# Kernel tuning notes

Hardware: AMD Instinct MI355X
Metric: run time of the kernel (lower is better)

Reference implementation:

```python
"""Hybrid bidirectional encoder block: parallel RG-LRU and windowed GQA mixers with sigmoid-gated merge.

Inputs:
  x: (BATCH, SEQ, D_MODEL) float32 residual stream.
  Per-layer parameters are stacked on a leading DEPTH axis.
Output: (BATCH, SEQ, D_MODEL).

Per layer:
  xn = RMSNorm(x)
  [u, g_lru, q, k, v, z_gate] = xn @ W_in               (single combined input projection)
  Mixer A: u -> centred depthwise conv (width 4) -> forward RG-LRU + backward RG-LRU (separate
           gate/decay params), summed, times gelu(g_lru)
  Mixer B: windowed GQA (|t-s| <= 128) with bidirectional ALiBi and a learned per-head sink logit,
           computed over banded 128-query blocks
  merge:   y = sigmoid(z_A) * y_A + sigmoid(z_B) * y_B ; x = x + y @ W_out
  x = x + SwiGLU(RMSNorm(x))
Final RMSNorm.
"""
import jax, jax.numpy as jnp
from jax import lax

D_MODEL = 1024
BATCH = 2
SEQ = 8192
DEPTH = 1

LRU_WIDTH = D_MODEL
LRU_HEADS = 16
LRU_BLOCK = LRU_WIDTH // LRU_HEADS
CONV_WIDTH = 4
CONV_LEFT = 2
RGLRU_C = 8.0
N_DIR = 2
N_HEADS = 16
N_KV_HEADS = 4
HEAD_DIM = 64
GROUP = N_HEADS // N_KV_HEADS
WINDOW = 128
BLOCK = 128
D_FF = ((8 * D_MODEL // 3 + 255) // 256) * 256
N_BRANCH = 2
Q_W = N_HEADS * HEAD_DIM
KV_W = N_KV_HEADS * HEAD_DIM
IN_W = 2 * LRU_WIDTH + Q_W + 2 * KV_W + N_BRANCH * D_MODEL
EPS = 1e-6
NEG_INF = -1e30


def rmsnorm(x, g):
    xf = x.astype(jnp.float32)
    y = xf * lax.rsqrt(jnp.mean(xf * xf, axis=-1, keepdims=True) + EPS)
    return (y * g.astype(jnp.float32)).astype(x.dtype)


def centred_depthwise_conv(u, w, b):
    s = u.shape[1]
    up = jnp.pad(u, ((0, 0), (CONV_LEFT, CONV_WIDTH - 1 - CONV_LEFT), (0, 0)))
    out = up[:, 0:s] * w[0]
    for k in range(1, CONV_WIDTH):
        out = out + up[:, k:k + s] * w[k]
    return out + b


def _linear_combine(left, right):
    a1, b1 = left
    a2, b2 = right
    return a1 * a2, a2 * b1 + b2


def rg_lru(u, lam, wa, ba, wx, bx, reverse):
    bsz, s, c = u.shape
    ub = u.reshape(bsz, s, LRU_HEADS, LRU_BLOCK)
    r = jax.nn.sigmoid(jnp.einsum("bshi,hij->bshj", ub, wa.astype(jnp.float32)).reshape(bsz, s, c) + ba.astype(jnp.float32))
    i = jax.nn.sigmoid(jnp.einsum("bshi,hij->bshj", ub, wx.astype(jnp.float32)).reshape(bsz, s, c) + bx.astype(jnp.float32))
    log_a = -RGLRU_C * r * jax.nn.softplus(-lam.astype(jnp.float32))
    a = jnp.exp(log_a)
    beta = jnp.sqrt(jnp.maximum(-jnp.expm1(2.0 * log_a), 0.0))
    _, h = lax.associative_scan(_linear_combine, (a, beta * (i * u)), axis=1, reverse=reverse)
    return h


def banded_alibi_sink_attention(q, k, v, sink):
    bsz, s = q.shape[0], q.shape[1]
    nb = s // BLOCK
    qb = (q.astype(jnp.float32) * (HEAD_DIM ** -0.5)).reshape(bsz, nb, BLOCK, N_KV_HEADS, GROUP, HEAD_DIM)

    def key_blocks(t):
        tp = jnp.pad(t.astype(jnp.float32), ((0, 0), (BLOCK, BLOCK), (0, 0), (0, 0)))
        tp = tp.reshape(bsz, nb + 2, BLOCK, N_KV_HEADS, HEAD_DIM)
        return jnp.concatenate([tp[:, j:j + nb] for j in range(3)], axis=2)

    kb = key_blocks(k)
    vb = key_blocks(v)
    scores = jnp.einsum("bnqkgd,bnskd->bnkgqs", qb, kb)

    q_loc = jnp.arange(BLOCK)
    k_loc = jnp.arange(3 * BLOCK)
    dist = q_loc[:, None] + BLOCK - k_loc[None, :]
    kpos = jnp.arange(nb)[:, None] * BLOCK - BLOCK + k_loc[None, :]
    valid = (jnp.abs(dist) <= WINDOW)[None] & ((kpos >= 0) & (kpos < s))[:, None, :]

    slopes = jnp.exp2(-8.0 * (jnp.arange(N_HEADS, dtype=jnp.float32) + 1.0) / N_HEADS)
    alibi = -slopes.reshape(N_KV_HEADS, GROUP, 1, 1) * jnp.abs(dist).astype(jnp.float32)
    scores = jnp.where(valid[None, :, None, None], scores + alibi, NEG_INF)

    sink_l = sink.astype(jnp.float32).reshape(1, 1, N_KV_HEADS, GROUP, 1, 1)
    m = jnp.maximum(jnp.max(scores, axis=-1, keepdims=True), sink_l)
    p = jnp.exp(scores - m)
    denom = jnp.sum(p, axis=-1, keepdims=True) + jnp.exp(sink_l - m)
    o = jnp.einsum("bnkgqs,bnskd->bnqkgd", p / denom, vb)
    return o.reshape(bsz, s, Q_W)


def setup_inputs(seed: int = 0) -> dict:
    key = jax.random.key(seed)
    ks = jax.random.split(key, 20)
    f32 = jnp.float32
    x = jax.random.normal(ks[0], (BATCH, SEQ, D_MODEL), f32)
    norm_mix_g = 1.0 + 0.05 * jax.random.normal(ks[1], (DEPTH, D_MODEL), f32)
    w_in = jax.random.normal(ks[2], (DEPTH, D_MODEL, IN_W), f32) * D_MODEL ** -0.5
    b_gate = 0.01 * jax.random.normal(ks[3], (DEPTH, N_BRANCH * D_MODEL), f32)
    conv_w = jax.random.normal(ks[4], (DEPTH, CONV_WIDTH, LRU_WIDTH), f32) * CONV_WIDTH ** -0.5
    conv_b = 0.01 * jax.random.normal(ks[5], (DEPTH, LRU_WIDTH), f32)
    u = jax.random.uniform(ks[6], (DEPTH, N_DIR, LRU_WIDTH), f32, minval=0.9, maxval=0.999)
    p = u ** (1.0 / RGLRU_C)
    lru_lambda = jnp.log(p) - jnp.log1p(-p)
    lru_wa = jax.random.normal(ks[7], (DEPTH, N_DIR, LRU_HEADS, LRU_BLOCK, LRU_BLOCK), f32) * LRU_BLOCK ** -0.5
    lru_ba = 0.01 * jax.random.normal(ks[8], (DEPTH, N_DIR, LRU_WIDTH), f32)
    lru_wx = jax.random.normal(ks[9], (DEPTH, N_DIR, LRU_HEADS, LRU_BLOCK, LRU_BLOCK), f32) * LRU_BLOCK ** -0.5
    lru_bx = 0.01 * jax.random.normal(ks[10], (DEPTH, N_DIR, LRU_WIDTH), f32)
    attn_sink = 0.5 * jax.random.normal(ks[11], (DEPTH, N_HEADS), f32)
    w_out = jax.random.normal(ks[12], (DEPTH, D_MODEL, D_MODEL), f32) * D_MODEL ** -0.5
    norm_ffn_g = 1.0 + 0.05 * jax.random.normal(ks[13], (DEPTH, D_MODEL), f32)
    w_ffn_in = jax.random.normal(ks[14], (DEPTH, D_MODEL, 2 * D_FF), f32) * D_MODEL ** -0.5
    w_ffn_out = jax.random.normal(ks[15], (DEPTH, D_FF, D_MODEL), f32) * D_FF ** -0.5
    norm_final_g = 1.0 + 0.05 * jax.random.normal(ks[16], (D_MODEL,), f32)
    return {"x": x, "norm_mix_g": norm_mix_g, "w_in": w_in, "b_gate": b_gate,
            "conv_w": conv_w, "conv_b": conv_b, "lru_lambda": lru_lambda,
            "lru_wa": lru_wa, "lru_ba": lru_ba, "lru_wx": lru_wx, "lru_bx": lru_bx,
            "attn_sink": attn_sink, "w_out": w_out, "norm_ffn_g": norm_ffn_g,
            "w_ffn_in": w_ffn_in, "w_ffn_out": w_ffn_out, "norm_final_g": norm_final_g}


def reference(x, norm_mix_g, w_in, b_gate, conv_w, conv_b, lru_lambda, lru_wa, lru_ba,
              lru_wx, lru_bx, attn_sink, w_out, norm_ffn_g, w_ffn_in, w_ffn_out, norm_final_g):
    bsz, s, _ = x.shape
    splits = [LRU_WIDTH, 2 * LRU_WIDTH, 2 * LRU_WIDTH + Q_W, 2 * LRU_WIDTH + Q_W + KV_W,
              2 * LRU_WIDTH + Q_W + 2 * KV_W]
    for l in range(DEPTH):
        xn = rmsnorm(x, norm_mix_g[l])
        proj = xn @ w_in[l]
        u, g_lru, q, k, v, z = jnp.split(proj, splits, axis=-1)

        uc = centred_depthwise_conv(u, conv_w[l], conv_b[l]).astype(jnp.float32)
        h_fwd = rg_lru(uc, lru_lambda[l, 0], lru_wa[l, 0], lru_ba[l, 0], lru_wx[l, 0], lru_bx[l, 0], False)
        h_bwd = rg_lru(uc, lru_lambda[l, 1], lru_wa[l, 1], lru_ba[l, 1], lru_wx[l, 1], lru_bx[l, 1], True)
        y_a = ((h_fwd + h_bwd) * jax.nn.gelu(g_lru.astype(jnp.float32))).astype(x.dtype)

        y_b = banded_alibi_sink_attention(
            q.reshape(bsz, s, N_HEADS, HEAD_DIM),
            k.reshape(bsz, s, N_KV_HEADS, HEAD_DIM),
            v.reshape(bsz, s, N_KV_HEADS, HEAD_DIM),
            attn_sink[l]).astype(x.dtype)

        gates = jax.nn.sigmoid(z + b_gate[l]).reshape(bsz, s, N_BRANCH, D_MODEL)
        merged = gates[:, :, 0] * y_a + gates[:, :, 1] * y_b
        x = x + merged @ w_out[l]

        xn2 = rmsnorm(x, norm_ffn_g[l])
        gu = xn2 @ w_ffn_in[l]
        ff_gate, ff_up = jnp.split(gu, [D_FF], axis=-1)
        x = x + (jax.nn.silu(ff_gate) * ff_up) @ w_ffn_out[l]
    return rmsnorm(x, norm_final_g)
```

## Files before the change

### kernel.hip

```cpp
#include <hip/hip_runtime.h>
#include <hip/hip_cooperative_groups.h>
#include <cstdio>
#include <cstdint>
namespace cg = cooperative_groups;
namespace pg8 {
#define PG8_LAS __attribute__((address_space(3)))
typedef unsigned short bf16_t;
typedef short bf16x8 __attribute__((ext_vector_type(8)));
typedef float f32x4 __attribute__((ext_vector_type(4)));
typedef unsigned u32x4 __attribute__((ext_vector_type(4)));
constexpr int BM = 256, BK = 64, HALF = 128, HTB = HALF * BK * 2  , STAGE_BYTES = 8 * HTB, NXCD = 8, WGM = 8;

__host__ __device__ __forceinline__ int lds_byte(int r, int c) { const int st = (r >> 4) * 2 + (c >> 5), rr = r & 15, cc = c & 31, ob = rr * 64 + cc * 2; return st * 1024 + (ob ^ (((ob >> 9) & 1) << 5)); }
__host__ __device__ __forceinline__ void stage_rc(int b, int& R, int& C) { const int st = b / 1024, sb = b % 1024, swz = sb ^ (((sb >> 9) & 1) << 5); R = (st >> 1) * 16 + swz / 64; C = (st & 1) * 32 + (swz % 64) / 2; }
__host__ __device__ __forceinline__ int perm32(int rho) { const int n = rho >> 4, i = rho & 15; return 8 * (i >> 2) + 4 * n + (i & 3); }

struct Unit { int pm, pn; };
struct Gemm { const bf16_t* A; const bf16_t* Bt; int M, N, K; };

struct StaticOrder {
    int nM, nN, nwg, G, c;
    __host__ __device__ void init(int M, int N, int G_, int c_) { nM = M / BM; nN = N / BM; nwg = nM * nN; G = G_; c = c_; }
    __host__ __device__ bool next(int i, Unit& u) const {
        const long L = (long)i * G + c; if (L >= nwg) return false;
// ... 235 lines not shown
#define XB_TMO      128
#define XB_XCNT(j)  (256  + 64 * (j))
#define XB_XSUB(j)  (1280 + 64 * (j))
#define XB_XGEN(j)  (2304 + 64 * (j))
#define XB_TOP      3328
#define XB_TOPGEN   3392
#define XCD_BAR_WORDS 3456
#define XB_SPIN_CAP (1u << 18)

__device__ __forceinline__ unsigned xb_ld(unsigned* p)              { return __hip_atomic_load(p, __ATOMIC_RELAXED, __HIP_MEMORY_SCOPE_AGENT); }
__device__ __forceinline__ unsigned xb_add(unsigned* p, unsigned v) { return __hip_atomic_fetch_add(p, v, __ATOMIC_RELAXED, __HIP_MEMORY_SCOPE_AGENT); }
__device__ __forceinline__ unsigned xb_xcc_id() { return (unsigned)__builtin_amdgcn_s_getreg((3 << 11) | 20) & 0xFu; }
#define XB_SPIN(cond, bar) do { unsigned _sp = 0; while (cond) { __builtin_amdgcn_s_sleep(1); \
    if ((++_sp & 255u) == 0u) { if (xb_ld(&(bar)[XB_TMO])) break; if (_sp > XB_SPIN_CAP) { atomicAdd(&(bar)[XB_TMO], 1u); break; } } } } while (0)

struct XcdBarrier {
    unsigned* bar; unsigned x;
    volatile LAS unsigned* st;
};

__device__ __forceinline__ XcdBarrier xcd_barrier_post(unsigned* bar, volatile LAS unsigned* st) {
    XcdBarrier b; b.bar = bar; b.x = xb_xcc_id(); b.st = st;
    if (threadIdx.x == 0) (void)xb_add(&bar[XB_XCNT(b.x)], 1u);
    return b;
}
__device__ __forceinline__ void xcd_barrier_complete(unsigned* bar, unsigned x, unsigned& nloc, unsigned& nx) {
    const unsigned G = gridDim.x * gridDim.y * gridDim.z;
    unsigned sum, cnt, mine, sp = 0u;
    for (;;) {
        sum = 0u; cnt = 0u; mine = 0u;
#pragma unroll
        for (unsigned j = 0; j < 16; ++j) { const unsigned c = xb_ld(&bar[XB_XCNT(j)]); sum += c; cnt += (c > 0u) ? 1u : 0u; mine = (j == x) ? c : mine; }
        if (sum == G) break;
        __builtin_amdgcn_s_sleep(1);
        if ((++sp & 255u) == 0u) { if (xb_ld(&bar[XB_TMO])) break; if (sp > XB_SPIN_CAP) { atomicAdd(&bar[XB_TMO], 1u); break; } }
    }
    nloc = mine > 0u ? mine : 1u; nx = cnt > 0u ? cnt : 1u;
}

__device__ __forceinline__ void xcd_barrier(const XcdBarrier& b) {
    asm volatile("s_waitcnt vmcnt(0)" ::: "memory");
    __syncthreads();
    if (threadIdx.x == 0) {
        unsigned* bar = b.bar;
        __builtin_amdgcn_s_waitcnt(0);
        unsigned nloc = b.st[0], nx = b.st[1];
        if (nloc == 0u) { xcd_barrier_complete(bar, b.x, nloc, nx); b.st[0] = nloc; b.st[1] = nx; }
        const unsigned old = xb_add(&bar[XB_XSUB(b.x)], 1u);
        const unsigned gen = old / nloc;
        if (old + 1u == (gen + 1u) * nloc) {
            __builtin_amdgcn_fence(__ATOMIC_RELEASE, "agent");
            asm volatile("s_waitcnt vmcnt(0)" ::: "memory");
            const unsigned og = xb_add(&bar[XB_TOP], 1u);
            const unsigned tg = og / nx;
            if (og + 1u == (tg + 1u) * nx) xb_add(&bar[XB_TOPGEN], 1u);
            else XB_SPIN(xb_ld(&bar[XB_TOPGEN]) == tg, bar);
            __builtin_amdgcn_fence(__ATOMIC_ACQUIRE, "agent");
            xb_add(&bar[XB_XGEN(b.x)], 1u);
            asm volatile("s_waitcnt vmcnt(0)" ::: "memory");
        } else {
            XB_SPIN(xb_ld(&bar[XB_XGEN(b.x)]) == gen, bar);
            __builtin_amdgcn_fence(__ATOMIC_ACQUIRE, "agent");
            asm volatile("s_waitcnt vmcnt(0)" ::: "memory");
        }
    }
    __syncthreads();
}

template <int MODE>
__device__ __forceinline__ void transpose_item(const float* W, int K, int N, const float* gk, bf16* WT, LAS float* scr, int item, int lane) {
    const int nblk = N / 32, kb = item / nblk, nb = item % nblk, k0 = 64 * kb, n0 = 32 * nb;
#pragma unroll 8
    for (int i = 0; i < 32; ++i) { const int kk = 2 * i + (lane >> 5); float w = W[(size_t)(k0 + kk) * N + n0 + (lane & 31)]; if (gk) w *= gk[k0 + kk]; scr[kk * 33 + (lane & 31)] = w; }
    asm volatile("s_waitcnt lgkmcnt(0)" ::: "memory");
    const int c = lane & 7;
#pragma unroll
    for (int j = 0; j < 4; ++j) { const int n = (lane >> 3) + 8 * j; const LAS float* s = scr + (8 * c) * 33 + n;
        u32x4 o; o.x = pkbf(s[0 * 33], s[1 * 33]); o.y = pkbf(s[2 * 33], s[3 * 33]); o.z = pkbf(s[4 * 33], s[5 * 33]); o.w = pkbf(s[6 * 33], s[7 * 33]);
        const int nn = n0 + n; int drow = nn;
        if (MODE == 1) drow = (nn < DFF) ? ((nn >> 7) * 256 + (nn & 127)) : (((nn - DFF) >> 7) * 256 + 128 + ((nn - DFF) & 127));
        *(u32x4*)(WT + (size_t)drow * K + k0 + 8 * c) = o; }
    asm volatile("s_waitcnt lgkmcnt(0)" ::: "memory");
}

constexpr int KS_OFF = 0, KS_PITCH = 144, VTS_OFF = 320 * KS_PITCH, VTS_PITCH = 656;
__device__ __forceinline__ int crow(int r, int hi) { return (r & 3) + 8 * (r >> 2) + 4 * hi; }
__device__ __forceinline__ void attn_unit(LAS unsigned char* lds, bf16* proj, const bf16* vt, const float* sink, int b, int g, int qb, int tid) {
    const int lane = tid & 63, wave = __builtin_amdgcn_readfirstlane(tid >> 6), r32 = lane & 31, hi = lane >> 5;
    const int q0 = 64 * qb, kb = q0 - 128; const size_t rowbase = (size_t)b * S_;
    for (int id = tid; id < 2560; id += NTHR) { const int kr = id >> 3, c = id & 7, s = kb + kr; u32x4 v = {0u, 0u, 0u, 0u};
        if (s >= 0 && s < S_) v = *(const u32x4*)(proj + (rowbase + s) * INW + 3072 + 64 * g + 8 * c);
        *(LAS u32x4*)(lds + KS_OFF + kr * KS_PITCH + c * 16) = v; }
    for (int id = tid; id < 2560; id += NTHR) { const int d = id / 40, c = id - 40 * d, s = kb + 8 * c; u32x4 v = {0u, 0u, 0u, 0u};
        if (s >= 0 && s < S_) v = *(const u32x4*)(vt + (size_t)((b * 4 + g) * 64 + d) * S_ + s);
        *(LAS u32x4*)(lds + VTS_OFF + d * VTS_PITCH + c * 16) = v; }
    const int hh = 4 * g + (wave >> 1), qh = wave & 1, t = q0 + 32 * qh + r32;
    bf16* qp = proj + (rowbase + t) * INW + 2048 + 64 * hh;
    bf16x8 qf[4];
#pragma unroll
    for (int ds = 0; ds < 4; ++ds) qf[ds] = *(const bf16x8*)(qp + 16 * ds + 8 * hi);
    const float slope2 = exp2f(-0.5f * (float)(hh + 1)) * LOG2E, sink2 = sink[hh] * LOG2E;
    __syncthreads();
    float m = sink2, l = (hi == 0) ? 1.f : 0.f;
    f32x16 o0, o1;
#pragma unroll
    for (int i = 0; i < 16; ++i) { o0[i] = 0.f; o1[i] = 0.f; }
    for (int j = 0; j < 9; ++j) {
        const int kt = 32 * qh + 32 * j;
        f32x16 p;
#pragma unroll
        for (int i = 0; i < 16; ++i) p[i] = 0.f;
#pragma unroll
        for (int ds = 0; ds < 4; ++ds) { const bf16x8 kf = *(const LAS bf16x8*)(lds + KS_OFF + (kt + r32) * KS_PITCH + 32 * ds + 16 * hi);
            p = __builtin_amdgcn_mfma_f32_32x32x16_bf16(kf, qf[ds], p, 0, 0, 0); }
        float mx = -1e30f;
#pragma unroll
        for (int i = 0; i < 16; ++i) { const int kk = crow(i, hi), dist = r32 + 128 - 32 * j - kk, sa = kb + kt + kk;
            const bool valid = (dist <= 128) && (dist >= -128) && (sa >= 0) && (sa < S_);
            const float sc = valid ? (p[i] - slope2 * fabsf((float)dist)) : -1e30f; p[i] = sc; mx = fmaxf(mx, sc); }
        mx = fmaxf(mx, __shfl_xor(mx, 32));
        const float mnew = fmaxf(m, mx), alpha = ex2(m - mnew); m = mnew;
        float rs = 0.f;
#pragma unroll
        for (int i = 0; i < 16; ++i) { p[i] = ex2(p[i] - mnew); rs += p[i]; }
        l = l * alpha + rs;
#pragma unroll
        for (int i = 0; i < 16; ++i) { o0[i] *= alpha; o1[i] *= alpha; }
        u32x4 w0, w1;
        w0.x = pkbf(p[0], p[1]); w0.y = pkbf(p[2], p[3]); w0.z = pkbf(p[4], p[5]); w0.w = pkbf(p[6], p[7]);
        w1.x = pkbf(p[8], p[9]); w1.y = pkbf(p[10], p[11]); w1.z = pkbf(p[12], p[13]); w1.w = pkbf(p[14], p[15]);
        const bf16x8 pb0 = __builtin_bit_cast(bf16x8, w0), pb1 = __builtin_bit_cast(bf16x8, w1);
#pragma unroll
        for (int s = 0; s < 2; ++s) {
            const LAS unsigned char* vp = lds + VTS_OFF + r32 * VTS_PITCH + 2 * (kt + 16 * s + 4 * hi);
            u32x2 a0 = *(const LAS u32x2*)(vp), a1 = *(const LAS u32x2*)(vp + 16);
            u32x2 c0 = *(const LAS u32x2*)(vp + 32 * VTS_PITCH), c1 = *(const LAS u32x2*)(vp + 32 * VTS_PITCH + 16);
            u32x4 va = {a0.x, a0.y, a1.x, a1.y}, vc = {c0.x, c0.y, c1.x, c1.y};
            o0 = __builtin_amdgcn_mfma_f32_32x32x16_bf16(__builtin_bit_cast(bf16x8, va), s == 0 ? pb0 : pb1, o0, 0, 0, 0);
            o1 = __builtin_amdgcn_mfma_f32_32x32x16_bf16(__builtin_bit_cast(bf16x8, vc), s == 0 ? pb0 : pb1, o1, 0, 0, 0);
        }
    }
    l += __shfl_xor(l, 32);
    const float inv = 1.f / l;
#pragma unroll
    for (int g4 = 0; g4 < 4; ++g4) {
        u32x2 w; w.x = pkbf(o0[4 * g4] * inv, o0[4 * g4 + 1] * inv); w.y = pkbf(o0[4 * g4 + 2] * inv, o0[4 * g4 + 3] * inv);
        *(u32x2*)(qp + 8 * g4 + 4 * hi) = w;
        u32x2 w2; w2.x = pkbf(o1[4 * g4] * inv, o1[4 * g4 + 1] * inv); w2.y = pkbf(o1[4 * g4 + 2] * inv, o1[4 * g4 + 3] * inv);
        *(u32x2*)(qp + 32 + 8 * g4 + 4 * hi) = w2;
    }
    __syncthreads();
}

constexpr int SU_OFF = 0, SUCB_OFF = 16896, SUCB_PITCH = 144, SUCF_OFF = 35328, SAGG_OFF = 68608, SCAR_OFF = 76800;
template <bool PASS2>
__device__ __forceinline__ void scan_unit(LAS unsigned char* lds, const bf16* proj, const bf16* wg, const float* conv_w, const float* conv_b, const float* lam, const float* lba, const float* lbx,
                                          const float* b_gate, f32x4* cagg, bf16* merged, int b, int j, int h, int jl, int tid) {
    const int lane = tid & 63, wave = __builtin_amdgcn_readfirstlane(tid >> 6), cg_ = wave & 3, th = wave >> 2, c16 = lane & 15, q = lane >> 4;
    const int t0 = j * 128; const size_t rowbase = (size_t)b * S_;
    for (int id = tid; id < 131 * 8; id += NTHR) { const int rr = id >> 3, c = id & 7, t = t0 - 2 + rr; u32x4 v = {0u, 0u, 0u, 0u};
        if (t >= 0 && t < S_) v = *(const u32x4*)(proj + (rowbase + t) * INW + 64 * h + 8 * c);
        *(LAS u32x4*)(lds + SU_OFF + rr * 128 + c * 16) = v; }
    u32x4 pg[2], pza[2], pzb[2], pyb[2];
    if (PASS2) {
#pragma unroll
        for (int k = 0; k < 2; ++k) { const int id = tid + NTHR * k, tl = id >> 3, c8 = id & 7; const bf16* rp = proj + (rowbase + t0 + tl) * INW + 64 * h + 8 * c8;
            pg[k] = *(const u32x4*)(rp + 1024); pyb[k] = *(const u32x4*)(rp + 2048); pza[k] = *(const u32x4*)(rp + 3584); pzb[k] = *(const u32x4*)(rp + 4608); }
    }
    __syncthreads();
    { const int cp = tid & 31, tg = tid >> 5, ch0 = 64 * h + 2 * cp;
      float w0[4], w1[4];
#pragma unroll
      for (int k = 0; k < 4; ++k) { w0[k] = conv_w[k * 1024 + ch0]; w1[k] = conv_w[k * 1024 + ch0 + 1]; }
      const float bb0 = conv_b[ch0], bb1 = conv_b[ch0 + 1];
      float u0[11], u1[11];
#pragma unroll
      for (int r = 0; r < 11; ++r) { const unsigned w_ = *(const LAS unsigned*)(lds + SU_OFF + (8 * tg + r) * 128 + 4 * cp); u0[r] = bflo(w_); u1[r] = bfhi(w_); }
#pragma unroll
      for (int tt = 0; tt < 8; ++tt) { const float o0 = bb0 + w0[0] * u0[tt] + w0[1] * u0[tt + 1] + w0[2] * u0[tt + 2] + w0[3] * u0[tt + 3];
          const float o1 = bb1 + w1[0] * u1[tt] + w1[1] * u1[tt + 1] + w1[2] * u1[tt + 2] + w1[3] * u1[tt + 3]; const int tl = 8 * tg + tt;
          *(LAS unsigned*)(lds + SUCB_OFF + tl * SUCB_PITCH + 4 * cp) = pkbf(o0, o1);
          LAS float* f = (LAS float*)(lds + SUCF_OFF) + tl * 65 + 2 * cp; f[0] = o0; f[1] = o1; } }
    __syncthreads();
    f32x4 acc[4][4];
#pragma unroll
    for (int mt = 0; mt < 4; ++mt)
#pragma unroll
        for (int n = 0; n < 4; ++n) acc[mt][n] = (f32x4){0.f, 0.f, 0.f, 0.f};
    { bf16x8 bfr[4][2];
#pragma unroll
      for (int n = 0; n < 4; ++n)
#pragma unroll
          for (int ks = 0; ks < 2; ++ks) bfr[n][ks] = *(const bf16x8*)(wg + (size_t)(((((h * 4 + cg_) * 4 + n) * 2 + ks) * 64 + lane)) * 8);
#pragma unroll
      for (int mt = 0; mt < 4; ++mt)
#pragma unroll
          for (int ks = 0; ks < 2; ++ks) { const int trow = 64 * th + 16 * (c16 >> 2) + 4 * mt + (c16 & 3);
              const bf16x8 af = *(const LAS bf16x8*)(lds + SUCB_OFF + trow * SUCB_PITCH + (32 * ks + 8 * q) * 2);
#pragma unroll
              for (int n = 0; n < 4; ++n) acc[mt][n] = __builtin_amdgcn_mfma_f32_16x16x32_bf16(af, bfr[n][ks], acc[mt][n], 0, 0, 0); } }
    const int ch = 16 * cg_ + c16, gch = 64 * h + ch;
    float ba_[2], bx_[2], sp8[2];
#pragma unroll
    for (int d = 0; d < 2; ++d) { ba_[d] = lba[d * 1024 + gch]; bx_[d] = lbx[d * 1024 + gch]; const float z = -lam[d * 1024 + gch]; sp8[d] = 8.f * (fmaxf(z, 0.f) + log1pf(expf(-fabsf(z)))); }
    { const LAS float* ucf = (const LAS float*)(lds + SUCF_OFF) + (64 * th + 16 * q) * 65 + ch;
#pragma unroll
      for (int mt = 0; mt < 4; ++mt)
#pragma unroll
          for (int i = 0; i < 4; ++i) { const float uc = ucf[(4 * mt + i) * 65];
#pragma unroll
              for (int d = 0; d < 2; ++d) { const float r = sigm(acc[mt][2 * d][i] + ba_[d]), ig = sigm(acc[mt][2 * d + 1][i] + bx_[d]);
                  const float la = -r * sp8[d], a = ex2(la * LOG2E), x2 = 2.f * la;
                  const float em = (x2 > -0.1f) ? (-x2 * (1.f + x2 * (0.5f + x2 * (0.16666667f + x2 * 0.041666668f)))) : (1.f - a * a);
                  acc[mt][2 * d][i] = a; acc[mt][2 * d + 1][i] = sqrtf(fmaxf(em, 0.f)) * ig * uc; } } }
    float Af = 1.f, Hf = 0.f, Ab = 1.f, Hb = 0.f;
#pragma unroll
    for (int k = 0; k < 16; ++k) { const float a = acc[k >> 2][0][k & 3]; Hf = a * Hf + acc[k >> 2][1][k & 3]; Af *= a; }
#pragma unroll
    for (int k = 15; k >= 0; --k) { const float a = acc[k >> 2][2][k & 3]; Hb = a * Hb + acc[k >> 2][3][k & 3]; Ab *= a; }
    const int s = 4 * th + q;
    LAS f32x4* AG = (LAS f32x4*)(lds + SAGG_OFF);
    AG[s * 64 + ch] = (f32x4){Af, Hf, Ab, Hb};
    __syncthreads();
    if (!PASS2) {
        if (tid < 64) { float A = 1.f, H = 0.f, A2 = 1.f, H2 = 0.f;
#pragma unroll
            for (int sp = 0; sp < 8; ++sp) { const f32x4 v = AG[sp * 64 + tid]; H = v[0] * H + v[1]; A *= v[0]; }
#pragma unroll
            for (int sp = 7; sp >= 0; --sp) { const f32x4 v = AG[sp * 64 + tid]; H2 = v[2] * H2 + v[3]; A2 *= v[2]; }
            cagg[(size_t)(b * 64 + j) * 1024 + 64 * h + tid] = (f32x4){A, H, A2, H2}; }
    } else {
        const LAS float* car = (const LAS float*)(lds + SCAR_OFF) + jl * 128;
        float cf = car[ch], cb = car[64 + ch];
#pragma unroll
        for (int sp = 0; sp < 8; ++sp) { const f32x4 v = AG[sp * 64 + ch]; if (sp < s) cf = v[0] * cf + v[1]; }
#pragma unroll
        for (int sp = 7; sp >= 0; --sp) { const f32x4 v = AG[sp * 64 + ch]; if (sp > s) cb = v[2] * cb + v[3]; }
        float y[16];
        { float H = cf;
#pragma unroll
          for (int k = 0; k < 16; ++k) { H = acc[k >> 2][0][k & 3] * H + acc[k >> 2][1][k & 3]; y[k] = H; }
          H = cb;
#pragma unroll
          for (int k = 15; k >= 0; --k) { H = acc[k >> 2][2][k & 3] * H + acc[k >> 2][3][k & 3]; y[k] += H; } }
        { LAS float* sy = (LAS float*)(lds + SUCF_OFF) + (64 * th + 16 * q) * 65 + ch;
#pragma unroll
          for (int k = 0; k < 16; ++k) sy[k * 65] = y[k]; }
        __syncthreads();
        const int c8 = tid & 7;
        float bgA[8], bgB[8];
#pragma unroll
        for (int e = 0; e < 8; ++e) { bgA[e] = b_gate[64 * h + 8 * c8 + e]; bgB[e] = b_gate[1024 + 64 * h + 8 * c8 + e]; }
#pragma unroll
        for (int k = 0; k < 2; ++k) { const int id = tid + NTHR * k, tl = id >> 3; const LAS float* sy = (const LAS float*)(lds + SUCF_OFF) + tl * 65 + 8 * c8;
            float mv[8];
#pragma unroll
            for (int e2 = 0; e2 < 4; ++e2) {
                const unsigned gw = pg[k][e2], zaw = pza[k][e2], zbw = pzb[k][e2], ybw = pyb[k][e2];
#pragma unroll
                for (int hf = 0; hf < 2; ++hf) { const int e = 2 * e2 + hf;
                    const float gg = hf ? bfhi(gw) : bflo(gw), za = hf ? bfhi(zaw) : bflo(zaw), zb = hf ? bfhi(zbw) : bflo(zbw), yb = hf ? bfhi(ybw) : bflo(ybw);
                    const float zz = 0.7978845608028654f * (gg + 0.044715f * gg * gg * gg);
                    const float ya = sy[e] * gg * sigm(2.f * zz);
                    mv[e] = sigm(za + bgA[e]) * ya + sigm(zb + bgB[e]) * yb; } }
            u32x4 w; w.x = pkbf(mv[0], mv[1]); w.y = pkbf(mv[2], mv[3]); w.z = pkbf(mv[4], mv[5]); w.w = pkbf(mv[6], mv[7]);
            *(u32x4*)(merged + (rowbase + t0 + tl) * 1024 + 64 * h + 8 * c8) = w; }
    }
}

struct Params { const float* in[17]; float* out; unsigned char* ws; int ph_lo, ph_hi; };
enum { I_X = 0, I_GMIX, I_WIN, I_BGATE, I_CONVW, I_CONVB, I_LAM, I_WA, I_BA, I_WX, I_BX, I_SINK, I_WOUT, I_GFFN, I_WFFI, I_WFFO, I_GFIN };

__global__ void __launch_bounds__(NTHR, 2) fwd_kernel(Params P) {
    extern __shared__ __attribute__((aligned(16))) unsigned char lds_raw[];
    LAS unsigned char* lds = (LAS unsigned char*)lds_raw;
    const int tid = threadIdx.x, lane = tid & 63, wave = __builtin_amdgcn_readfirstlane(tid >> 6);
    const int G = gridDim.x, blk = blockIdx.x;
    unsigned char* ws = P.ws;
    bf16* Win_t = (bf16*)(ws + WS_WIN); bf16* Wffi_t = (bf16*)(ws + WS_WFFI); bf16* Wout_t = (bf16*)(ws + WS_WOUT); bf16* Wffo_t = (bf16*)(ws + WS_WFFO); bf16* WG = (bf16*)(ws + WS_WG);
    float* ss0 = (float*)(ws + WS_SS); float* ss1 = ss0 + M_; float* ss2 = ss1 + M_;
    f32x4* cagg = (f32x4*)(ws + WS_CAGG); bf16* VT = (bf16*)(ws + WS_VT); bf16* XB = (bf16*)(ws + WS_XB); bf16* MERGED = XB;
    bf16* PROJ = (bf16*)(ws + WS_PROJ); bf16* X1B = (bf16*)(ws + WS_X1B); bf16* HB = (bf16*)(ws + WS_H);
    const int lo = P.ph_lo, hi = P.ph_hi;
    volatile LAS unsigned* bst = (volatile LAS unsigned*)(lds + 131072 + 64);
    if (tid < 2) bst[tid] = 0u;
    __syncthreads();
    XcdBarrier bar = xcd_barrier_post((unsigned*)(ws + WS_BAR), bst);
    if (hi - lo > 1) cg::this_grid().sync();
#define IN(k) (lo <= (k) && (k) < hi)
#define SEAM(k) do { if (IN(k) && IN((k) + 1)) xcd_barrier(bar); } while (0)

    if (IN(0)) {
        LAS float* scr = (LAS float*)(lds + wave * 16384);
        const int gw = blk * NWAVES + wave, NGW = G * NWAVES;
        constexpr int I_A = (D_ / 64) * (INW / 32), I_B = I_A, I_C = (D_ / 64) * (D_ / 32), I_D = (DFF / 64) * (D_ / 32), NITEMS = I_A + I_B + I_C + I_D;
        for (int it = gw; it < NITEMS; it += NGW) {
            int r = it;
            if (r < I_A) { transpose_item<0>(P.in[I_WIN], D_, INW, P.in[I_GMIX], Win_t, scr, r, lane); continue; } r -= I_A;
            if (r < I_B) { transpose_item<1>(P.in[I_WFFI], D_, INW, P.in[I_GFFN], Wffi_t, scr, r, lane); continue; } r -= I_B;
            if (r < I_C) { transpose_item<0>(P.in[I_WOUT], D_, D_, nullptr, Wout_t, scr, r, lane); continue; } r -= I_C;
            transpose_item<0>(P.in[I_WFFO], DFF, D_, nullptr, Wffo_t, scr, r, lane);
        }
        for (int m = gw; m < M_; m += NGW) { const f32x4* xr = (const f32x4*)(P.in[I_X] + (size_t)m * D_) + lane; f32x4 v[4]; float s = 0.f;
#pragma unroll
            for (int jx = 0; jx < 4; ++jx) { v[jx] = xr[64 * jx]; s += (v[jx][0] * v[jx][0] + v[jx][1] * v[jx][1]) + (v[jx][2] * v[jx][2] + v[jx][3] * v[jx][3]); }
            s = wave_sum(s); if (lane == 0) ss0[m] = s;
            u32x2* o8 = (u32x2*)(XB + (size_t)m * D_) + lane;
#pragma unroll
            for (int jx = 0; jx < 4; ++jx) { u32x2 w; w.x = pkbf(v[jx][0], v[jx][1]); w.y = pkbf(v[jx][2], v[jx][3]); o8[64 * jx] = w; } }
        for (int i = blk * NTHR + tid; i < 2 * M_; i += G * NTHR) ss1[i] = 0.f;
        for (int f = blk * NTHR + tid; f < 16 * 4 * 4 * 2 * 64; f += G * NTHR) { const int ln = f & 63, ks = (f >> 6) & 1, n = (f >> 7) & 3, cgx = (f >> 9) & 3, hh = f >> 11;
            const float* src = ((n & 1) ? P.in[I_WX] : P.in[I_WA]) + (size_t)(((n >> 1) * 16 + hh) * 64) * 64; const int col = 16 * cgx + (ln & 15), k0 = 32 * ks + 8 * (ln >> 4);
            u32x4 w; w.x = pkbf(src[(k0 + 0) * 64 + col], src[(k0 + 1) * 64 + col]); w.y = pkbf(src[(k0 + 2) * 64 + col], src[(k0 + 3) * 64 + col]);
            w.z = pkbf(src[(k0 + 4) * 64 + col], src[(k0 + 5) * 64 + col]); w.w = pkbf(src[(k0 + 6) * 64 + col], src[(k0 + 7) * 64 + col]);
            *(u32x4*)(WG + (size_t)f * 8) = w; }
    }
    SEAM(0);
    if (IN(1)) {
        pg8::Gemm g{XB, Win_t, M_, INW, D_}; pg8::StaticOrder S; S.init(M_, INW, G, blk);
        pg8::EpiProj E{PROJ, VT, ss0, QSCALE};
        pg8::gemm_phase<pg8::EpiProj, pg8::StaticOrder, true, true>(lds, g, S, E);
    }
    SEAM(1);
    if (IN(2)) {
        for (int u = blk; u < 1024; u += G) { const int g = u & 3, rest = u >> 2; attn_unit(lds, PROJ, VT, P.in[I_SINK], rest >> 7, g, rest & 127, tid); }
        for (int u = blk; u < 2048; u += G) { const int h = u & 15, rest = u >> 4;
            scan_unit<false>(lds, PROJ, WG, P.in[I_CONVW], P.in[I_CONVB], P.in[I_LAM], P.in[I_BA], P.in[I_BX], P.in[I_BGATE], cagg, MERGED, rest >> 6, rest & 63, h, 0, tid); }
    }
    SEAM(2);
    if (IN(3)) {
        for (int rr = blk; rr < 256; rr += G) { const int b = rr >> 7, h = (rr >> 3) & 15, run = rr & 7, j0 = 8 * run;
            __syncthreads();
            if (wave == 0) { float H = 0.f; LAS float* car = (LAS float*)(lds + SCAR_OFF);
#pragma unroll 8
                for (int jj = 0; jj < j0 + 8; ++jj) { if (jj >= j0) car[(jj - j0) * 128 + lane] = H; const f32x4 v = cagg[(size_t)(b * 64 + jj) * 1024 + 64 * h + lane]; H = v[0] * H + v[1]; } }
            if (wave == 1) { float H = 0.f; LAS float* car = (LAS float*)(lds + SCAR_OFF);
#pragma unroll 8
                for (int jj = 63; jj >= j0; --jj) { if (jj < j0 + 8) car[(jj - j0) * 128 + 64 + lane] = H; const f32x4 v = cagg[(size_t)(b * 64 + jj) * 1024 + 64 * h + lane]; H = v[2] * H + v[3]; } }
            for (int jl = 0; jl < 8; ++jl)
                scan_unit<true>(lds, PROJ, WG, P.in[I_CONVW], P.in[I_CONVB], P.in[I_LAM], P.in[I_BA], P.in[I_BX], P.in[I_BGATE], cagg, MERGED, b, j0 + jl, h, jl, tid);
        }
    }
    SEAM(3);
    if (IN(4)) {
        pg8::Gemm g{MERGED, Wout_t, M_, D_, D_}; pg8::StaticOrder S; S.init(M_, D_, G, blk);
        pg8::EpiResid E{P.in[I_X], P.out, X1B, ss1};
        pg8::gemm_phase<pg8::EpiResid, pg8::StaticOrder, true, true>(lds, g, S, E);
    }
    SEAM(4);
    if (IN(5)) {
        pg8::Gemm g{X1B, Wffi_t, M_, INW, D_}; pg8::StaticOrder S; S.init(M_, INW, G, blk);
        pg8::EpiSwiGLU E{HB, ss1};
        pg8::gemm_phase<pg8::EpiSwiGLU, pg8::StaticOrder, true, true>(lds, g, S, E);
    }
    SEAM(5);
    if (IN(6)) {
        pg8::Gemm g{HB, Wffo_t, M_, D_, DFF}; pg8::StaticOrder S; S.init(M_, D_, G, blk);
        pg8::EpiResid E{P.out, P.out, nullptr, ss2};
        pg8::gemm_phase<pg8::EpiResid, pg8::StaticOrder, true, true>(lds, g, S, E);
    }
    SEAM(6);
    if (IN(7)) {
        const int gw = blk * NWAVES + wave, NGW = G * NWAVES;
        f32x4 gf[4];
#pragma unroll
        for (int jx = 0; jx < 4; ++jx) gf[jx] = ((const f32x4*)P.in[I_GFIN])[lane + 64 * jx];
        for (int m = gw; m < M_; m += NGW) { f32x4* xr = (f32x4*)(P.out + (size_t)m * D_) + lane; const float rs = rsqrtf(ss2[m] * (1.0f / 1024.0f) + 1e-6f);
#pragma unroll
            for (int jx = 0; jx < 4; ++jx) { f32x4 v = xr[64 * jx]; xr[64 * jx] = v * rs * gf[jx]; } }
    }
#undef IN
#undef SEAM
}

extern "C" void kernel_launch(void* const* d_in, const int* in_sizes, int n_in, void* d_out, int out_size, void* d_ws, size_t ws_size, hipStream_t stream) {
    static int grid = 0;
    if (grid == 0) {
        if (n_in != 17 || out_size != M_ * D_ || ws_size < WS_END) { fprintf(stderr, "kernel_launch: unexpected problem (n_in %d, out %d, ws %zu)\n", n_in, out_size, ws_size); grid = -1; return; }
        int dev = 0, cus = 0, per_cu = 0;
        if (hipGetDevice(&dev) != hipSuccess || hipDeviceGetAttribute(&cus, hipDeviceAttributeMultiprocessorCount, dev) != hipSuccess) { grid = -1; return; }
        if (hipFuncSetAttribute((const void*)fwd_kernel, hipFuncAttributeMaxDynamicSharedMemorySize, LDS_BYTES) != hipSuccess) { fprintf(stderr, "kernel_launch: hipFuncSetAttribute failed\n"); grid = -1; return; }
        if (hipOccupancyMaxActiveBlocksPerMultiprocessor(&per_cu, (const void*)fwd_kernel, NTHR, LDS_BYTES) != hipSuccess || per_cu < 1) { fprintf(stderr, "kernel_launch: occupancy query says %d blocks/CU\n", per_cu); grid = -1; return; }
        grid = cus;
    }
    if (grid < 0) return;
    if (hipMemsetAsync((char*)d_ws + WS_BAR, 0, BAR_BYTES, stream) != hipSuccess) { fprintf(stderr, "kernel_launch: memset failed\n"); return; }
    Params p{};
    for (int i = 0; i < 17; ++i) p.in[i] = (const float*)d_in[i];
    p.out = (float*)d_out; p.ws = (unsigned char*)d_ws;
#if MK_LAUNCHES == 1
    p.ph_lo = 0; p.ph_hi = NPH;
    void* args[] = {&p};
    hipError_t e = hipLaunchCooperativeKernel((const void*)fwd_kernel, dim3(grid), dim3(NTHR), args, LDS_BYTES, stream);
    if (e != hipSuccess) fprintf(stderr, "kernel_launch: cooperative launch failed: %s (grid %d)\n", hipGetErrorString(e), grid);
#else
    for (int ph = 0; ph < NPH; ++ph) { p.ph_lo = ph; p.ph_hi = ph + 1; hipLaunchKernelGGL(fwd_kernel, dim3(grid), dim3(NTHR), LDS_BYTES, stream, p); }
#endif
}
```

Before: 917.8 us.

## Restructure RG-LRU scan into 8-chunk runs with prefetch and LDS-staged weights

```diff
diff --git a/kernel.hip b/kernel.hip
--- a/kernel.hip
+++ b/kernel.hip
@@ -411,123 +411,142 @@
     __syncthreads();
 }
 
-constexpr int SU_OFF = 0, SUCB_OFF = 16896, SUCB_PITCH = 144, SUCF_OFF = 35328, SAGG_OFF = 68608, SCAR_OFF = 76800;
+constexpr int SU_OFF = 0, SUCB_OFF = 16896, SUCB_PITCH = 144, SUCF_OFF = 35328, SAGG_OFF = 68608, SCAR_OFF = 76800, SBG_OFF = 80896, SCW_OFF = 81408, SWG_OFF = 82688;
 template <bool PASS2>
-__device__ __forceinline__ void scan_unit(LAS unsigned char* lds, const bf16* proj, const bf16* wg, const float* conv_w, const float* conv_b, const float* lam, const float* lba, const float* lbx,
-                                          const float* b_gate, f32x4* cagg, bf16* merged, int b, int j, int h, int jl, int tid) {
+__device__ __forceinline__ void scan_run(LAS unsigned char* lds, const bf16* proj, const bf16* wg, const float* conv_w, const float* conv_b, const float* lam, const float* lba, const float* lbx,
+                                         const float* b_gate, f32x4* cagg, bf16* merged, int b, int h, int j0, int tid) {
     const int lane = tid & 63, wave = __builtin_amdgcn_readfirstlane(tid >> 6), cg_ = wave & 3, th = wave >> 2, c16 = lane & 15, q = lane >> 4;
-    const int t0 = j * 128; const size_t rowbase = (size_t)b * S_;
-    for (int id = tid; id < 131 * 8; id += NTHR) { const int rr = id >> 3, c = id & 7, t = t0 - 2 + rr; u32x4 v = {0u, 0u, 0u, 0u};
-        if (t >= 0 && t < S_) v = *(const u32x4*)(proj + (rowbase + t) * INW + 64 * h + 8 * c);
-        *(LAS u32x4*)(lds + SU_OFF + rr * 128 + c * 16) = v; }
-    u32x4 pg[2], pza[2], pzb[2], pyb[2];
-    if (PASS2) {
-#pragma unroll
-        for (int k = 0; k < 2; ++k) { const int id = tid + NTHR * k, tl = id >> 3, c8 = id & 7; const bf16* rp = proj + (rowbase + t0 + tl) * INW + 64 * h + 8 * c8;
-            pg[k] = *(const u32x4*)(rp + 1024); pyb[k] = *(const u32x4*)(rp + 2048); pza[k] = *(const u32x4*)(rp + 3584); pzb[k] = *(const u32x4*)(rp + 4608); }
-    }
-    __syncthreads();
-    { const int cp = tid & 31, tg = tid >> 5, ch0 = 64 * h + 2 * cp;
-      float w0[4], w1[4];
-#pragma unroll
-      for (int k = 0; k < 4; ++k) { w0[k] = conv_w[k * 1024 + ch0]; w1[k] = conv_w[k * 1024 + ch0 + 1]; }
-      const float bb0 = conv_b[ch0], bb1 = conv_b[ch0 + 1];
-      float u0[11], u1[11];
-#pragma unroll
-      for (int r = 0; r < 11; ++r) { const unsigned w_ = *(const LAS unsigned*)(lds + SU_OFF + (8 * tg + r) * 128 + 4 * cp); u0[r] = bflo(w_); u1[r] = bfhi(w_); }
-#pragma unroll
-      for (int tt = 0; tt < 8; ++tt) { const float o0 = bb0 + w0[0] * u0[tt] + w0[1] * u0[tt + 1] + w0[2] * u0[tt + 2] + w0[3] * u0[tt + 3];
-          const float o1 = bb1 + w1[0] * u1[tt] + w1[1] * u1[tt + 1] + w1[2] * u1[tt + 2] + w1[3] * u1[tt + 3]; const int tl = 8 * tg + tt;
-          *(LAS unsigned*)(lds + SUCB_OFF + tl * SUCB_PITCH + 4 * cp) = pkbf(o0, o1);
-          LAS float* f = (LAS float*)(lds + SUCF_OFF) + tl * 65 + 2 * cp; f[0] = o0; f[1] = o1; } }
-    __syncthreads();
-    f32x4 acc[4][4];
-#pragma unroll
-    for (int mt = 0; mt < 4; ++mt)
-#pragma unroll
-        for (int n = 0; n < 4; ++n) acc[mt][n] = (f32x4){0.f, 0.f, 0.f, 0.f};
-    { bf16x8 bfr[4][2];
-#pragma unroll
-      for (int n = 0; n < 4; ++n)
-#pragma unroll
-          for (int ks = 0; ks < 2; ++ks) bfr[n][ks] = *(const bf16x8*)(wg + (size_t)(((((h * 4 + cg_) * 4 + n) * 2 + ks) * 64 + lane)) * 8);
-#pragma unroll
-      for (int mt = 0; mt < 4; ++mt)
-#pragma unroll
-          for (int ks = 0; ks < 2; ++ks) { const int trow = 64 * th + 16 * (c16 >> 2) + 4 * mt + (c16 & 3);
-              const bf16x8 af = *(const LAS bf16x8*)(lds + SUCB_OFF + trow * SUCB_PITCH + (32 * ks + 8 * q) * 2);
-#pragma unroll
-              for (int n = 0; n < 4; ++n) acc[mt][n] = __builtin_amdgcn_mfma_f32_16x16x32_bf16(af, bfr[n][ks], acc[mt][n], 0, 0, 0); } }
+    const size_t rowbase = (size_t)b * S_;
+    u32x4 pu[3];
+#define SC_LOAD_U(jj) do { _Pragma("unroll") for (int k_ = 0; k_ < 3; ++k_) { const int id_ = tid + NTHR * k_; pu[k_] = (u32x4){0u, 0u, 0u, 0u}; \
+        if (id_ < 131 * 8) { const int rr_ = id_ >> 3, c_ = id_ & 7, t_ = (jj) * 128 - 2 + rr_; if (t_ >= 0 && t_ < S_) pu[k_] = *(const u32x4*)(proj + (rowbase + t_) * INW + 64 * h + 8 * c_); } } } while (0)
+#define SC_STORE_U() do { _Pragma("unroll") for (int k_ = 0; k_ < 3; ++k_) { const int id_ = tid + NTHR * k_; if (id_ < 131 * 8) *(LAS u32x4*)(lds + SU_OFF + (id_ >> 3) * 128 + (id_ & 7) * 16) = pu[k_]; } } while (0)
+    SC_LOAD_U(j0);
+#pragma unroll
+    for (int k = 0; k < 4; ++k) { const int id = tid + NTHR * k; *(LAS u32x4*)(lds + SWG_OFF + id * 16) = *(const u32x4*)(wg + (size_t)h * 16384 + id * 8); }
     const int ch = 16 * cg_ + c16, gch = 64 * h + ch;
     float ba_[2], bx_[2], sp8[2];
 #pragma unroll
-    for (int d = 0; d < 2; ++d) { ba_[d] = lba[d * 1024 + gch]; bx_[d] = lbx[d * 1024 + gch]; const float z = -lam[d * 1024 + gch]; sp8[d] = 8.f * (fmaxf(z, 0.f) + log1pf(expf(-fabsf(z)))); }
-    { const LAS float* ucf = (const LAS float*)(lds + SUCF_OFF) + (64 * th + 16 * q) * 65 + ch;
-#pragma unroll
-      for (int mt = 0; mt < 4; ++mt)
-#pragma unroll
-          for (int i = 0; i < 4; ++i) { const float uc = ucf[(4 * mt + i) * 65];
-#pragma unroll
-              for (int d = 0; d < 2; ++d) { const float r = sigm(acc[mt][2 * d][i] + ba_[d]), ig = sigm(acc[mt][2 * d + 1][i] + bx_[d]);
-                  const float la = -r * sp8[d], a = ex2(la * LOG2E), x2 = 2.f * la;
-                  const float em = (x2 > -0.1f) ? (-x2 * (1.f + x2 * (0.5f + x2 * (0.16666667f + x2 * 0.041666668f)))) : (1.f - a * a);
-                  acc[mt][2 * d][i] = a; acc[mt][2 * d + 1][i] = sqrtf(fmaxf(em, 0.f)) * ig * uc; } } }
-    float Af = 1.f, Hf = 0.f, Ab = 1.f, Hb = 0.f;
-#pragma unroll
-    for (int k = 0; k < 16; ++k) { const float a = acc[k >> 2][0][k & 3]; Hf = a * Hf + acc[k >> 2][1][k & 3]; Af *= a; }
-#pragma unroll
-    for (int k = 15; k >= 0; --k) { const float a = acc[k >> 2][2][k & 3]; Hb = a * Hb + acc[k >> 2][3][k & 3]; Ab *= a; }
-    const int s = 4 * th + q;
-    LAS f32x4* AG = (LAS f32x4*)(lds + SAGG_OFF);
-    AG[s * 64 + ch] = (f32x4){Af, Hf, Ab, Hb};
-    __syncthreads();
-    if (!PASS2) {
-        if (tid < 64) { float A = 1.f, H = 0.f, A2 = 1.f, H2 = 0.f;
-#pragma unroll
-            for (int sp = 0; sp < 8; ++sp) { const f32x4 v = AG[sp * 64 + tid]; H = v[0] * H + v[1]; A *= v[0]; }
-#pragma unroll
-            for (int sp = 7; sp >= 0; --sp) { const f32x4 v = AG[sp * 64 + tid]; H2 = v[2] * H2 + v[3]; A2 *= v[2]; }
-            cagg[(size_t)(b * 64 + j) * 1024 + 64 * h + tid] = (f32x4){A, H, A2, H2}; }
-    } else {
-        const LAS float* car = (const LAS float*)(lds + SCAR_OFF) + jl * 128;
-        float cf = car[ch], cb = car[64 + ch];
-#pragma unroll
-        for (int sp = 0; sp < 8; ++sp) { const f32x4 v = AG[sp * 64 + ch]; if (sp < s) cf = v[0] * cf + v[1]; }
-#pragma unroll
-        for (int sp = 7; sp >= 0; --sp) { const f32x4 v = AG[sp * 64 + ch]; if (sp > s) cb = v[2] * cb + v[3]; }
-        float y[16];
-        { float H = cf;
-#pragma unroll
-          for (int k = 0; k < 16; ++k) { H = acc[k >> 2][0][k & 3] * H + acc[k >> 2][1][k & 3]; y[k] = H; }
-          H = cb;
-#pragma unroll
-          for (int k = 15; k >= 0; --k) { H = acc[k >> 2][2][k & 3] * H + acc[k >> 2][3][k & 3]; y[k] += H; } }
-        { LAS float* sy = (LAS float*)(lds + SUCF_OFF) + (64 * th + 16 * q) * 65 + ch;
-#pragma unroll
-          for (int k = 0; k < 16; ++k) sy[k * 65] = y[k]; }
+    for (int d = 0; d < 2; ++d) { ba_[d] = -LOG2E * lba[d * 1024 + gch]; bx_[d] = -LOG2E * lbx[d * 1024 + gch]; const float z = -lam[d * 1024 + gch]; sp8[d] = 8.f * (fmaxf(z, 0.f) + log1pf(expf(-fabsf(z)))); }
+    const int cp = tid & 31, tg = tid >> 5;
+    const int c8 = tid & 7;
+    if (tid < 64) { LAS float* cw = (LAS float*)(lds + SCW_OFF);
+#pragma unroll
+        for (int k = 0; k < 4; ++k) cw[k * 64 + tid] = conv_w[k * 1024 + 64 * h + tid];
+        cw[4 * 64 + tid] = conv_b[64 * h + tid];
+        if (PASS2) { LAS float* bg = (LAS float*)(lds + SBG_OFF); bg[tid] = -LOG2E * b_gate[64 * h + tid]; bg[64 + tid] = -LOG2E * b_gate[1024 + 64 * h + tid]; } }
+    if (PASS2) {
+        if (wave == 0) { float H = 0.f; LAS float* car = (LAS float*)(lds + SCAR_OFF);
+#pragma unroll 8
+            for (int jj = 0; jj < j0 + 8; ++jj) { if (jj >= j0) car[(jj - j0) * 128 + lane] = H; const f32x4 v = cagg[(size_t)(b * 64 + jj) * 1024 + 64 * h + lane]; H = v[0] * H + v[1]; } }
+        if (wave == 1) { float H = 0.f; LAS float* car = (LAS float*)(lds + SCAR_OFF);
+#pragma unroll 8
+            for (int jj = 63; jj >= j0; --jj) { if (jj < j0 + 8) car[(jj - j0) * 128 + 64 + lane] = H; const f32x4 v = cagg[(size_t)(b * 64 + jj) * 1024 + 64 * h + lane]; H = v[2] * H + v[3]; } }
+    }
+    for (int jl = 0; jl < 8; ++jl) {
+        const int j = j0 + jl, t0 = j * 128;
+        SC_STORE_U();
+        if (jl < 7) SC_LOAD_U(j + 1);
+        u32x4 pg[2], pza[2], pzb[2], pyb[2];
+        if (PASS2) {
+#pragma unroll
+            for (int k = 0; k < 2; ++k) { const int id = tid + NTHR * k, tl = id >> 3; const bf16* rp = proj + (rowbase + t0 + tl) * INW + 64 * h + 8 * c8;
+                pg[k] = *(const u32x4*)(rp + 1024); pyb[k] = *(const u32x4*)(rp + 2048); pza[k] = *(const u32x4*)(rp + 3584); pzb[k] = *(const u32x4*)(rp + 4608); }
+        }
         __syncthreads();
-        const int c8 = tid & 7;
-        float bgA[8], bgB[8];
-#pragma unroll
-        for (int e = 0; e < 8; ++e) { bgA[e] = b_gate[64 * h + 8 * c8 + e]; bgB[e] = b_gate[1024 + 64 * h + 8 * c8 + e]; }
-#pragma unroll
-        for (int k = 0; k < 2; ++k) { const int id = tid + NTHR * k, tl = id >> 3; const LAS float* sy = (const LAS float*)(lds + SUCF_OFF) + tl * 65 + 8 * c8;
-            float mv[8];
-#pragma unroll
-            for (int e2 = 0; e2 < 4; ++e2) {
-                const unsigned gw = pg[k][e2], zaw = pza[k][e2], zbw = pzb[k][e2], ybw = pyb[k][e2];
-#pragma unroll
-                for (int hf = 0; hf < 2; ++hf) { const int e = 2 * e2 + hf;
-                    const float gg = hf ? bfhi(gw) : bflo(gw), za = hf ? bfhi(zaw) : bflo(zaw), zb = hf ? bfhi(zbw) : bflo(zbw), yb = hf ? bfhi(ybw) : bflo(ybw);
-                    const float zz = 0.7978845608028654f * (gg + 0.044715f * gg * gg * gg);
-                    const float ya = sy[e] * gg * sigm(2.f * zz);
-                    mv[e] = sigm(za + bgA[e]) * ya + sigm(zb + bgB[e]) * yb; } }
-            u32x4 w; w.x = pkbf(mv[0], mv[1]); w.y = pkbf(mv[2], mv[3]); w.z = pkbf(mv[4], mv[5]); w.w = pkbf(mv[6], mv[7]);
-            *(u32x4*)(merged + (rowbase + t0 + tl) * 1024 + 64 * h + 8 * c8) = w; }
-    }
-}
-
-struct Params { const float* in[17]; float* out; unsigned char* ws; int ph_lo, ph_hi; };
+        { float u0[11], u1[11], w0[4], w1[4]; const LAS float* cw = (const LAS float*)(lds + SCW_OFF) + 2 * cp;
+#pragma unroll
+          for (int k = 0; k < 4; ++k) { w0[k] = cw[k * 64]; w1[k] = cw[k * 64 + 1]; }
+          const float bb0 = cw[4 * 64], bb1 = cw[4 * 64 + 1];
+#pragma unroll
+          for (int r = 0; r < 11; ++r) { const unsigned w_ = *(const LAS unsigned*)(lds + SU_OFF + (8 * tg + r) * 128 + 4 * cp); u0[r] = bflo(w_); u1[r] = bfhi(w_); }
+#pragma unroll
+          for (int tt = 0; tt < 8; ++tt) { const float o0 = bb0 + w0[0] * u0[tt] + w0[1] * u0[tt + 1] + w0[2] * u0[tt + 2] + w0[3] * u0[tt + 3];
+              const float o1 = bb1 + w1[0] * u1[tt] + w1[1] * u1[tt + 1] + w1[2] * u1[tt + 2] + w1[3] * u1[tt + 3]; const int tl = 8 * tg + tt;
+              *(LAS unsigned*)(lds + SUCB_OFF + tl * SUCB_PITCH + 4 * cp) = pkbf(o0, o1);
+              LAS float* f = (LAS float*)(lds + SUCF_OFF) + tl * 65 + 2 * cp; f[0] = o0; f[1] = o1; } }
+        __syncthreads();
+        f32x4 acc[4][4];
+#pragma unroll
+        for (int mt = 0; mt < 4; ++mt)
+#pragma unroll
+            for (int n = 0; n < 4; ++n) acc[mt][n] = (f32x4){0.f, 0.f, 0.f, 0.f};
+#pragma unroll
+        for (int ks = 0; ks < 2; ++ks) { bf16x8 af[4];
+#pragma unroll
+            for (int mt = 0; mt < 4; ++mt) { const int trow = 64 * th + 16 * (c16 >> 2) + 4 * mt + (c16 & 3); af[mt] = *(const LAS bf16x8*)(lds + SUCB_OFF + trow * SUCB_PITCH + (32 * ks + 8 * q) * 2); }
+#pragma unroll
+            for (int n = 0; n < 4; ++n) { const bf16x8 bfr = *(const LAS bf16x8*)(lds + SWG_OFF + (((cg_ * 4 + n) * 2 + ks) * 64 + lane) * 16);
+#pragma unroll
+                for (int mt = 0; mt < 4; ++mt) acc[mt][n] = __builtin_amdgcn_mfma_f32_16x16x32_bf16(af[mt], bfr, acc[mt][n], 0, 0, 0); } }
+        { const LAS float* ucf = (const LAS float*)(lds + SUCF_OFF) + (64 * th + 16 * q) * 65 + ch;
+#pragma unroll
+          for (int mt = 0; mt < 4; ++mt)
+#pragma unroll
+              for (int i = 0; i < 4; ++i) { const float uc = ucf[(4 * mt + i) * 65];
+#pragma unroll
+                  for (int d = 0; d < 2; ++d) { const float e1 = ex2(-LOG2E * acc[mt][2 * d][i] + ba_[d]), e2 = ex2(-LOG2E * acc[mt][2 * d + 1][i] + bx_[d]);
+                      const float r = rcp_(1.f + e1), la = -r * sp8[d], a = ex2(la * LOG2E), x2 = 2.f * la, p2 = 1.f + e2;
+                      const float em = (x2 > -0.1f) ? (-x2 * (1.f + x2 * (0.5f + x2 * (0.16666667f + x2 * 0.041666668f)))) : (1.f - a * a);
+                      const float bi = em * __builtin_amdgcn_rsqf(fmaxf(em * p2 * p2, 1e-37f));
+                      acc[mt][2 * d][i] = a; acc[mt][2 * d + 1][i] = bi * uc; } } }
+        float Af = 1.f, Hf = 0.f, Ab = 1.f, Hb = 0.f;
+#pragma unroll
+        for (int k = 0; k < 16; ++k) { const float a = acc[k >> 2][0][k & 3]; Hf = a * Hf + acc[k >> 2][1][k & 3]; Af *= a; }
+#pragma unroll
+        for (int k = 15; k >= 0; --k) { const float a = acc[k >> 2][2][k & 3]; Hb = a * Hb + acc[k >> 2][3][k & 3]; Ab *= a; }
+        const int s = 4 * th + q;
+        LAS f32x4* AG = (LAS f32x4*)(lds + SAGG_OFF);
+        AG[s * 64 + ch] = (f32x4){Af, Hf, Ab, Hb};
+        __syncthreads();
+        if (!PASS2) {
+            if (tid < 64) { float A = 1.f, H = 0.f, A2 = 1.f, H2 = 0.f;
+#pragma unroll
+                for (int sp = 0; sp < 8; ++sp) { const f32x4 v = AG[sp * 64 + tid]; H = v[0] * H + v[1]; A *= v[0]; }
+#pragma unroll
+                for (int sp = 7; sp >= 0; --sp) { const f32x4 v = AG[sp * 64 + tid]; H2 = v[2] * H2 + v[3]; A2 *= v[2]; }
+                cagg[(size_t)(b * 64 + j) * 1024 + 64 * h + tid] = (f32x4){A, H, A2, H2}; }
+        } else {
+            const LAS float* car = (const LAS float*)(lds + SCAR_OFF) + jl * 128;
+            float cf = car[ch], cb = car[64 + ch];
+            const LAS f32x2* AG2 = (const LAS f32x2*)(lds + SAGG_OFF) + 2 * ch;
+#pragma unroll
+            for (int sp = 0; sp < 8; ++sp) { const f32x2 v = AG2[sp * 128]; if (sp < s) cf = v[0] * cf + v[1]; }
+            asm volatile("" ::: "memory");
+#pragma unroll
+            for (int sp = 7; sp >= 0; --sp) { const f32x2 v = AG2[sp * 128 + 1]; if (sp > s) cb = v[0] * cb + v[1]; }
+            float y[16];
+            { float H = cf;
+#pragma unroll
+              for (int k = 0; k < 16; ++k) { H = acc[k >> 2][0][k & 3] * H + acc[k >> 2][1][k & 3]; y[k] = H; }
+              H = cb;
+#pragma unroll
+              for (int k = 15; k >= 0; --k) { H = acc[k >> 2][2][k & 3] * H + acc[k >> 2][3][k & 3]; y[k] += H; } }
+            { LAS float* sy = (LAS float*)(lds + SUCF_OFF) + (64 * th + 16 * q) * 65 + ch;
+#pragma unroll
+              for (int k = 0; k < 16; ++k) sy[k * 65] = y[k]; }
+            __syncthreads();
+#pragma unroll
+            for (int k = 0; k < 2; ++k) { const int id = tid + NTHR * k, tl = id >> 3; const LAS float* sy = (const LAS float*)(lds + SUCF_OFF) + tl * 65 + 8 * c8;
+                float mv[8]; const LAS float* bgA = (const LAS float*)(lds + SBG_OFF) + 8 * c8; const LAS float* bgB = bgA + 64;
+#pragma unroll
+                for (int e2 = 0; e2 < 4; ++e2) {
+                    const unsigned gw = pg[k][e2], zaw = pza[k][e2], zbw = pzb[k][e2], ybw = pyb[k][e2];
+#pragma unroll
+                    for (int hf = 0; hf < 2; ++hf) { const int e = 2 * e2 + hf;
+                        const float gg = hf ? bfhi(gw) : bflo(gw), za = hf ? bfhi(zaw) : bflo(zaw), zb = hf ? bfhi(zbw) : bflo(zbw), yb = hf ? bfhi(ybw) : bflo(ybw);
+                        const float zz = (-2.f * LOG2E * 0.7978845608028654f) * (gg + 0.044715f * gg * gg * gg);
+                        const float pgl = 1.f + fminf(ex2(zz), 6.0e10f), pa = 1.f + fminf(ex2(-LOG2E * za + bgA[e]), 6.0e10f), pb = 1.f + fminf(ex2(-LOG2E * zb + bgB[e]), 6.0e10f);
+                        mv[e] = (sy[e] * gg * pb + yb * pa * pgl) * rcp_(pa * pb * pgl); } }
+                u32x4 w; w.x = pkbf(mv[0], mv[1]); w.y = pkbf(mv[2], mv[3]); w.z = pkbf(mv[4], mv[5]); w.w = pkbf(mv[6], mv[7]);
+                *(u32x4*)(merged + (rowbase + t0 + tl) * 1024 + 64 * h + 8 * c8) = w; }
+        }
+    }
+#undef SC_LOAD_U
+#undef SC_STORE_U
+}
+
+struct Params { const float* in[17]; float* out; unsigned char* ws; int ph_lo, ph_hi, cg_seams, pad; };
 enum { I_X = 0, I_GMIX, I_WIN, I_BGATE, I_CONVW, I_CONVB, I_LAM, I_WA, I_BA, I_WX, I_BX, I_SINK, I_WOUT, I_GFFN, I_WFFI, I_WFFO, I_GFIN };
 
 __global__ void __launch_bounds__(NTHR, 2) fwd_kernel(Params P) {
@@ -545,9 +564,8 @@
     if (tid < 2) bst[tid] = 0u;
     __syncthreads();
     XcdBarrier bar = xcd_barrier_post((unsigned*)(ws + WS_BAR), bst);
-    if (hi - lo > 1) cg::this_grid().sync();
 #define IN(k) (lo <= (k) && (k) < hi)
-#define SEAM(k) do { if (IN(k) && IN((k) + 1)) xcd_barrier(bar); } while (0)
+#define SEAM(k) do { if (IN(k) && IN((k) + 1)) { if (P.cg_seams) cg::this_grid().sync(); else xcd_barrier(bar); } } while (0)
 
     if (IN(0)) {
         LAS float* scr = (LAS float*)(lds + wave * 16384);
@@ -583,22 +601,14 @@
     SEAM(1);
     if (IN(2)) {
         for (int u = blk; u < 1024; u += G) { const int g = u & 3, rest = u >> 2; attn_unit(lds, PROJ, VT, P.in[I_SINK], rest >> 7, g, rest & 127, tid); }
-        for (int u = blk; u < 2048; u += G) { const int h = u & 15, rest = u >> 4;
-            scan_unit<false>(lds, PROJ, WG, P.in[I_CONVW], P.in[I_CONVB], P.in[I_LAM], P.in[I_BA], P.in[I_BX], P.in[I_BGATE], cagg, MERGED, rest >> 6, rest & 63, h, 0, tid); }
+        for (int rr = blk; rr < 256; rr += G) { const int b = rr >> 7, h = (rr >> 3) & 15, run = rr & 7;
+            scan_run<false>(lds, PROJ, WG, P.in[I_CONVW], P.in[I_CONVB], P.in[I_LAM], P.in[I_BA], P.in[I_BX], P.in[I_BGATE], cagg, MERGED, b, h, 8 * run, tid); }
     }
     SEAM(2);
     if (IN(3)) {
-        for (int rr = blk; rr < 256; rr += G) { const int b = rr >> 7, h = (rr >> 3) & 15, run = rr & 7, j0 = 8 * run;
+        for (int rr = blk; rr < 256; rr += G) { const int b = rr >> 7, h = (rr >> 3) & 15, run = rr & 7;
             __syncthreads();
-            if (wave == 0) { float H = 0.f; LAS float* car = (LAS float*)(lds + SCAR_OFF);
-#pragma unroll 8
-                for (int jj = 0; jj < j0 + 8; ++jj) { if (jj >= j0) car[(jj - j0) * 128 + lane] = H; const f32x4 v = cagg[(size_t)(b * 64 + jj) * 1024 + 64 * h + lane]; H = v[0] * H + v[1]; } }
-            if (wave == 1) { float H = 0.f; LAS float* car = (LAS float*)(lds + SCAR_OFF);
-#pragma unroll 8
-                for (int jj = 63; jj >= j0; --jj) { if (jj < j0 + 8) car[(jj - j0) * 128 + 64 + lane] = H; const f32x4 v = cagg[(size_t)(b * 64 + jj) * 1024 + 64 * h + lane]; H = v[2] * H + v[3]; } }
-            for (int jl = 0; jl < 8; ++jl)
-                scan_unit<true>(lds, PROJ, WG, P.in[I_CONVW], P.in[I_CONVB], P.in[I_LAM], P.in[I_BA], P.in[I_BX], P.in[I_BGATE], cagg, MERGED, b, j0 + jl, h, jl, tid);
-        }
+            scan_run<true>(lds, PROJ, WG, P.in[I_CONVW], P.in[I_CONVB], P.in[I_LAM], P.in[I_BA], P.in[I_BX], P.in[I_BGATE], cagg, MERGED, b, h, 8 * run, tid); }
     }
     SEAM(3);
     if (IN(4)) {
@@ -648,7 +658,7 @@
     for (int i = 0; i < 17; ++i) p.in[i] = (const float*)d_in[i];
     p.out = (float*)d_out; p.ws = (unsigned char*)d_ws;
 #if MK_LAUNCHES == 1
-    p.ph_lo = 0; p.ph_hi = NPH;
+    p.ph_lo = 0; p.ph_hi = NPH; p.cg_seams = 0;
     void* args[] = {&p};
     hipError_t e = hipLaunchCooperativeKernel((const void*)fwd_kernel, dim3(grid), dim3(NTHR), args, LDS_BYTES, stream);
     if (e != hipSuccess) fprintf(stderr, "kernel_launch: cooperative launch failed: %s (grid %d)\n", hipGetErrorString(e), grid);
```

Result: faster. 845.6 us (-7.9%).
